# Kernel tuning notes

Measured on AMD Instinct MI355X. Metric: run time of the kernel, lower is better.

The kernel has to match this reference:

```python
import jax
import jax.numpy as jnp
from jax import lax

D_MODEL = 2048
BATCH = 4
SEQ = 2048
DEPTH = 2
DEC_BATCH = 128
DEC_SEQ = 1
PAST_LEN = 16384

N_GROUPS = 4
G_WIDTH = D_MODEL // N_GROUPS
A_CONV = 3
RET_HEADS = 4
RET_DK = G_WIDTH // RET_HEADS
RET_DV = G_WIDTH // RET_HEADS
RET_CHUNK = 128
ROPE_BASE = 10000.0
RWKV_HEAD = 64
RWKV_HEADS = G_WIDTH // RWKV_HEAD
W_LORA = 64
A_LORA = 64
G_LORA = 128
SHIFT_W = 3 * G_WIDTH + W_LORA + A_LORA + G_LORA
RWKV_GN_EPS = 64e-5
D_CONV = 31
N_MEM = 256
XA_HEADS = 4
XA_HD = D_MODEL // XA_HEADS
D_FF = 4 * D_MODEL
A_COLS = 3 * G_WIDTH
B_COLS = 4 * G_WIDTH
C_COLS = SHIFT_W
D_COLS = 2 * G_WIDTH
P_IN = A_COLS + B_COLS + C_COLS + D_COLS
EPS = 1e-6


def rmsnorm(x, g):
    xf = x.astype(jnp.float32)
    y = xf * lax.rsqrt(jnp.mean(xf * xf, axis=-1, keepdims=True) + EPS)
    return (y * g.astype(jnp.float32)).astype(x.dtype)


def layernorm_lastdim(x, eps):
    xf = x.astype(jnp.float32)
    mu = jnp.mean(xf, axis=-1, keepdims=True)
    var = jnp.mean(jnp.square(xf - mu), axis=-1, keepdims=True)
    return (xf - mu) * lax.rsqrt(var + eps)


def causal_dwconv(x_ext, w):
    return lax.conv_general_dilated(x_ext, w[:, None, :].astype(x_ext.dtype), window_strides=(1,), padding='VALID', dimension_numbers=('NWC', 'WIO', 'NWC'), feature_group_count=x_ext.shape[-1])


def rotary(x, pos):
    d = x.shape[-1]
    inv = ROPE_BASE ** (-jnp.arange(0, d, 2, dtype=jnp.float32) / d)
    ang = pos.astype(jnp.float32)[:, None] * inv[None, :]
    cos = jnp.cos(ang)[None, :, None, :]
    sin = jnp.sin(ang)[None, :, None, :]
    x1, x2 = jnp.split(x.astype(jnp.float32), 2, axis=-1)
    return jnp.concatenate([x1 * cos - x2 * sin, x2 * cos + x1 * sin], axis=-1)


def retention_log_decay():
    return jnp.log1p(-jnp.exp2(-5.0 - jnp.arange(RET_HEADS, dtype=jnp.float32)))


def retention_chunk(S, qkv, lg):
    q, k, v = qkv
    L = q.shape[1]
    idx = jnp.arange(L, dtype=jnp.float32)
    diff = idx[:, None] - idx[None, :]
    dmat = jnp.where(diff[None] >= 0, jnp.exp(lg[:, None, None] * jnp.maximum(diff, 0.0)[None]), 0.0)
    scores = jnp.einsum('bihd,bjhd->bhij', q, k) * dmat[None]
    inner = jnp.einsum('bhij,bjhe->bihe', scores, v)
    q_dec = jnp.exp(lg[None, :] * (idx[:, None] + 1.0))
    cross = jnp.einsum('bihd,bhde->bihe', q, S) * q_dec[None, :, :, None]
    k_dec = jnp.exp(lg[None, :] * (L - 1.0 - idx[:, None]))
    S_new = jnp.exp(lg * L)[None, :, None, None] * S + jnp.einsum('bjhd,bjhe->bhde', k * k_dec[None, :, :, None], v)
    return S_new, inner + cross


def retention(q, k, v, S0):
    B, L, H, _ = q.shape
    C = RET_CHUNK if L % RET_CHUNK == 0 else L
    n = L // C
    def to_chunks(t):
        return t.reshape(B, n, C, H, t.shape[-1]).swapaxes(0, 1)
    lg = retention_log_decay()
    S, out = lax.scan(lambda S, c: retention_chunk(S, c, lg), S0, (to_chunks(q), to_chunks(k), to_chunks(v)))
    return out.swapaxes(0, 1).reshape(B, L, H, -1), S


def wkv7_scan(S0, r, w, k, v, kk, a):
    def step(S, inp):
        r_t, w_t, k_t, v_t, kk_t, a_t = inp
        sa = jnp.einsum('bhij,bhj->bhi', S, -kk_t)
        S = S * w_t[:, :, None, :] + sa[..., None] * (kk_t * a_t)[:, :, None, :] + v_t[..., None] * k_t[:, :, None, :]
        return S, jnp.einsum('bhij,bhj->bhi', S, r_t)
    def tm(t):
        return jnp.moveaxis(t, 1, 0)
    S, out = lax.scan(step, S0, (tm(r), tm(w), tm(k), tm(v), tm(kk), tm(a)))
    return jnp.moveaxis(out, 0, 1), S


def token_mixers(h, st, p, pos0):
    st_a, st_ret, st_shift, st_wkv, st_d = st
    B, L, _ = h.shape
    f32 = jnp.float32
    dt = h.dtype
    proj = h @ p['w_in']
    pa, pb, pc, pd = jnp.split(proj, [A_COLS, A_COLS + B_COLS, A_COLS + B_COLS + C_COLS], axis=-1)

    a_b, a_c, a_h = jnp.split(pa, 3, axis=-1)
    u = a_c * a_h
    u_ext = jnp.concatenate([st_a.astype(u.dtype), u], axis=1)
    y_a = a_b * causal_dwconv(u_ext, p['conv_a_w'])
    new_a = u_ext[:, -(A_CONV - 1):]

    q, k, v, g = jnp.split(pb, 4, axis=-1)
    pos = pos0 + jnp.arange(L)
    q = rotary(q.reshape(B, L, RET_HEADS, RET_DK), pos)
    k = rotary(k.reshape(B, L, RET_HEADS, RET_DK), pos) * (RET_DK ** -0.5)
    v = v.reshape(B, L, RET_HEADS, RET_DV).astype(f32)
    o_b, new_ret = retention(q, k, v, st_ret.astype(f32))
    y_b = jax.nn.silu(g.astype(f32)) * layernorm_lastdim(o_b, EPS).reshape(B, L, G_WIDTH)

    prev = jnp.concatenate([st_shift[:, None, :].astype(pc.dtype), pc[:, :-1]], axis=1)
    xs = pc + (prev - pc) * p['mu_c']
    new_shift = pc[:, -1]
    r, kc, vc, wl, al, gl = jnp.split(xs, [G_WIDTH, 2 * G_WIDTH, 3 * G_WIDTH, 3 * G_WIDTH + W_LORA, 3 * G_WIDTH + W_LORA + A_LORA], axis=-1)
    w = -jax.nn.softplus(-(p['w0'] + jnp.tanh(wl) @ p['w2'])) - 0.5
    decay = jnp.exp(-jnp.exp(w.astype(f32)))
    a = jax.nn.sigmoid((p['a0'] + al @ p['a2']).astype(f32))
    gate = (jax.nn.sigmoid(gl) @ p['g2']).astype(f32)
    def hs(t):
        return t.astype(f32).reshape(B, L, RWKV_HEADS, RWKV_HEAD)
    kk = hs(kc * p['k_k'])
    kk = kk / jnp.maximum(jnp.sqrt(jnp.sum(kk * kk, axis=-1, keepdims=True)), 1e-12)
    a4 = hs(a)
    k4 = hs(kc.astype(f32) * (1.0 + (a - 1.0) * p['k_a'].astype(f32)))
    r4 = hs(r)
    v4 = hs(vc)
    o_c, new_wkv = wkv7_scan(st_wkv.astype(f32), r4, hs(decay), k4, v4, kk, a4)
    o_c = layernorm_lastdim(o_c, RWKV_GN_EPS).reshape(B, L, G_WIDTH) * p['lnx_g'].astype(f32) + p['lnx_b'].astype(f32)
    bonus = jnp.sum(r4 * k4 * p['r_k'].astype(f32).reshape(RWKV_HEADS, RWKV_HEAD), axis=-1, keepdims=True) * v4
    y_c = (o_c + bonus.reshape(B, L, G_WIDTH)) * gate

    d1, d2 = jnp.split(pd, 2, axis=-1)
    u_d = d1 * jax.nn.sigmoid(d2)
    ud_ext = jnp.concatenate([st_d.astype(u_d.dtype), u_d], axis=1)
    c = causal_dwconv(ud_ext, p['conv_d_w']) + p['conv_d_b']
    c = layernorm_lastdim(c, EPS) * p['ln_d_g'].astype(f32) + p['ln_d_b'].astype(f32)
    y_d = jax.nn.silu(c)
    new_d = ud_ext[:, -(D_CONV - 1):]

    y = jnp.concatenate([y_a.astype(dt), y_b.astype(dt), y_c.astype(dt), y_d.astype(dt)], axis=-1) @ p['w_out']
    new_st = (new_a.astype(st_a.dtype), new_ret.astype(st_ret.dtype), new_shift.astype(st_shift.dtype), new_wkv.astype(st_wkv.dtype), new_d.astype(st_d.dtype))
    return y, new_st


def memory_kv(mem, p):
    B, M, _ = mem.shape
    mn = rmsnorm(mem, p['g_mem'])
    mk = (mn @ p['wk_x']).reshape(B, M, XA_HEADS, XA_HD)
    mv = (mn @ p['wv_x']).reshape(B, M, XA_HEADS, XA_HD)
    return mk, mv


def cross_attention(h, mk, mv, p):
    B, L, _ = h.shape
    q = (h @ p['wq_x']).reshape(B, L, XA_HEADS, XA_HD)
    s = jnp.einsum('blhd,bmhd->bhlm', q.astype(jnp.float32), mk.astype(jnp.float32)) * (XA_HD ** -0.5)
    pr = jax.nn.softmax(s, axis=-1)
    o = jnp.einsum('bhlm,bmhd->blhd', pr, mv.astype(jnp.float32)).reshape(B, L, D_MODEL)
    return o.astype(h.dtype) @ p['wo_x']


def trunk_layer(x, mk, mv, st, p, pos0):
    y, new_st = token_mixers(rmsnorm(x, p['g_mix']), st, p, pos0)
    x = x + y
    x = x + cross_attention(rmsnorm(x, p['g_xa']), mk, mv, p)
    hm = rmsnorm(x, p['g_mlp'])
    x = x + jnp.square(jax.nn.relu(hm @ p['w_up'])) @ p['w_down']
    return x, new_st


def setup_inputs(seed: int = 0) -> dict:
    key = jax.random.key(seed)
    ks = iter(jax.random.split(key, 48))
    def nrm(shape, scale):
        return jax.random.normal(next(ks), shape, jnp.float32) * scale
    def unif(shape, lo, hi):
        return lo + (hi - lo) * jax.random.uniform(next(ks), shape, jnp.float32)
    G = G_WIDTH
    return {
        'x_prompt': nrm((BATCH, SEQ, D_MODEL), 1.0),
        'x_sample': nrm((DEC_BATCH, DEC_SEQ, D_MODEL), 1.0),
        'mem_prompt': nrm((BATCH, N_MEM, D_MODEL), 1.0),
        'state_conv_a': nrm((DEPTH, DEC_BATCH, A_CONV - 1, G), 1.0),
        'state_ret': nrm((DEPTH, DEC_BATCH, RET_HEADS, RET_DK, RET_DV), 1.0),
        'state_shift': nrm((DEPTH, DEC_BATCH, SHIFT_W), 1.0),
        'state_wkv': nrm((DEPTH, DEC_BATCH, RWKV_HEADS, RWKV_HEAD, RWKV_HEAD), 0.5),
        'state_conv_d': nrm((DEPTH, DEC_BATCH, D_CONV - 1, G), 1.0),
        'cache_mem_k': nrm((DEPTH, DEC_BATCH, N_MEM, XA_HEADS, XA_HD), 1.0),
        'cache_mem_v': nrm((DEPTH, DEC_BATCH, N_MEM, XA_HEADS, XA_HD), 1.0),
        'g_mix': 1.0 + nrm((DEPTH, D_MODEL), 0.02),
        'w_in': nrm((DEPTH, D_MODEL, P_IN), D_MODEL ** -0.5),
        'conv_a_w': nrm((DEPTH, A_CONV, G), A_CONV ** -0.5),
        'mu_c': unif((DEPTH, SHIFT_W), 0.0, 1.0),
        'w0': unif((DEPTH, G), -6.0, -1.0),
        'w2': nrm((DEPTH, W_LORA, G), 0.5 * W_LORA ** -0.5),
        'a0': nrm((DEPTH, G), 0.1),
        'a2': nrm((DEPTH, A_LORA, G), A_LORA ** -0.5),
        'g2': nrm((DEPTH, G_LORA, G), G_LORA ** -0.5),
        'k_k': 1.0 + nrm((DEPTH, G), 0.1),
        'k_a': 1.0 + nrm((DEPTH, G), 0.1),
        'r_k': nrm((DEPTH, G), 0.1),
        'lnx_g': 1.0 + nrm((DEPTH, G), 0.02),
        'lnx_b': nrm((DEPTH, G), 0.02),
        'conv_d_w': nrm((DEPTH, D_CONV, G), D_CONV ** -0.5),
# ... rest of the reference not shown
```

## Files before the change

### kernel.hip

```cpp
#include <hip/hip_runtime.h>
#include <cstdio>
#include <cstdint>
namespace pg8 {
#define PG8_LAS __attribute__((address_space(3)))
typedef unsigned short bf16_t;
typedef short bf16x8 __attribute__((ext_vector_type(8)));
typedef float f32x4 __attribute__((ext_vector_type(4)));
typedef unsigned u32x4 __attribute__((ext_vector_type(4)));
constexpr int BM = 256, BK = 64, HALF = 128, HTB = HALF * BK * 2  , STAGE_BYTES = 8 * HTB, NXCD = 8, WGM = 8;

__host__ __device__ __forceinline__ int lds_byte(int r, int c) { const int st = (r >> 4) * 2 + (c >> 5), rr = r & 15, cc = c & 31, ob = rr * 64 + cc * 2; return st * 1024 + (ob ^ (((ob >> 9) & 1) << 5)); }
__host__ __device__ __forceinline__ void stage_rc(int b, int& R, int& C) { const int st = b / 1024, sb = b % 1024, swz = sb ^ (((sb >> 9) & 1) << 5); R = (st >> 1) * 16 + swz / 64; C = (st & 1) * 32 + (swz % 64) / 2; }
__host__ __device__ __forceinline__ int perm32(int rho) { const int n = rho >> 4, i = rho & 15; return 8 * (i >> 2) + 4 * n + (i & 3); }

struct Unit { int pm, pn; };
struct Gemm { const bf16_t* A; const bf16_t* Bt; int M, N, K, lda, ldb; size_t ksb; };

struct StaticOrder {
    int nM, nN, nwg, G, c;
    __host__ __device__ void init(int M, int N, int G_, int c_) { nM = M / BM; nN = N / BM; nwg = nM * nN; G = G_; c = c_; }
    __host__ __device__ bool next(int i, Unit& u) const {
        const long L = (long)i * G + c; if (L >= nwg) return false;
        int wgid = (int)L; { const int q = nwg / NXCD, r = nwg % NXCD, xcd = wgid % NXCD, off = wgid / NXCD; wgid = (xcd < r ? xcd * (q + 1) : r * (q + 1) + (xcd - r) * q) + off; }
        const int nig = WGM * nN, gid = wgid / nig, fm = gid * WGM, gsz = (nM - fm) < WGM ? (nM - fm) : WGM;
// ... 144 lines not shown
    O_SHS = O_SHP + (size_t)DEPTH * NB * SHW, O_WKVP = O_SHS + (size_t)DEPTH * NS * SHW, O_WKVS = O_WKVP + (size_t)DEPTH * NB * 8 * 64 * 64,
    O_CDP = O_WKVS + (size_t)DEPTH * NS * 8 * 64 * 64, O_CDS = O_CDP + (size_t)DEPTH * NB * 30 * 512, O_MKP = O_CDS + (size_t)DEPTH * NS * 30 * 512,
    O_MVP = O_MKP + (size_t)DEPTH * MMEM * DM, O_END = O_MVP + (size_t)DEPTH * MMEM * DM;
static_assert(O_END == 56178688, "d_out size");

constexpr size_t MiB = 1u << 20;
constexpr size_t al256(size_t x) { return (x + 255) & ~(size_t)255; }
constexpr size_t WS_CTL = 0, CTL_ZERO_BYTES = 1 * MiB;
constexpr size_t WS_ROPE = 1 * MiB;
constexpr size_t SZ_WIN = (size_t)PIN * DM * 2, SZ_SQ = (size_t)DM * DM * 2, SZ_WUP = (size_t)DFF * DM * 2, SZ_WDN = (size_t)DM * LDU * 2;
constexpr size_t LW_IN = 0, LW_OUT = LW_IN + SZ_WIN, LW_Q = LW_OUT + SZ_SQ, LW_O = LW_Q + SZ_SQ, LW_UP = LW_O + SZ_SQ, LW_DN = LW_UP + SZ_WUP,
    LW_W2 = LW_DN + SZ_WDN, LW_A2 = LW_W2 + 512 * 64 * 2, LW_G2 = LW_A2 + 512 * 64 * 2, LW_STRIDE = LW_G2 + 512 * 128 * 2;
constexpr size_t WS_WL = 4 * MiB;
constexpr size_t WS_WKV = al256(WS_WL + 2 * LW_STRIDE);
constexpr size_t WS_XF = al256(WS_WKV + (size_t)8192 * DM * 2);
constexpr size_t WS_HN = al256(WS_XF + (size_t)MT * DM * 4);
constexpr size_t WS_MN = al256(WS_HN + (size_t)MPAD * DM * 2);
constexpr size_t WS_MK = al256(WS_MN + (size_t)MMEM * DM * 2);
constexpr size_t WS_MVT = al256(WS_MK + (size_t)2 * MMEM * DM * 2);
constexpr size_t WS_P = al256(WS_MVT + (size_t)2 * MMEM * DM * 2);
constexpr size_t WS_YC = al256(WS_P + (size_t)MPAD * PIN * 2);
constexpr size_t WS_Q = al256(WS_YC + (size_t)MT * DM * 2);
constexpr size_t WS_O = al256(WS_Q + (size_t)MT * DM * 2);
constexpr size_t WS_U = al256(WS_O + (size_t)MT * DM * 2);
constexpr size_t WS_RW = al256(WS_U + (size_t)MT * LDU * 2);
constexpr size_t WS_GATE = al256(WS_RW + (size_t)MT * 8 * 896);
constexpr size_t WS_OC = al256(WS_GATE + (size_t)MT * 512 * 4);
constexpr size_t WS_KVT = al256(WS_OC + (size_t)MT * 512 * 4);
constexpr size_t WS_SSQ = al256(WS_KVT + (size_t)16 * 16 * 128 * 128 * 4);
constexpr size_t WS_SPL = al256(WS_SSQ + (size_t)MP * 8 * 4);
constexpr size_t WS_STB = al256(WS_SPL + (size_t)2 * NS * DM * 4);
constexpr size_t WS_CK = al256(WS_STB + (size_t)16 * 16 * 128 * 128 * 2);
constexpr size_t WS_CP = al256(WS_CK + (size_t)4096 * 6912);
constexpr size_t WS_END = al256(WS_CP + (size_t)4096 * 4 * 3072);
static_assert(WS_END < (size_t)1700 * MiB, "d_ws map");
constexpr int CW_BAR = 4096;

constexpr int SCR_BYTES = 147456;
constexpr int MISC_OFF = SCR_BYTES;
constexpr int LDS_BYTES = SCR_BYTES + 1024;

#define GAS __attribute__((address_space(1)))
#define LAS __attribute__((address_space(3)))
typedef unsigned short bf16;
typedef unsigned v4u __attribute__((ext_vector_type(4)));
typedef unsigned v2u __attribute__((ext_vector_type(2)));
typedef float f32x4 __attribute__((ext_vector_type(4)));
typedef float f32x2 __attribute__((ext_vector_type(2)));
typedef short bf16x8 __attribute__((ext_vector_type(8)));
typedef short bf16x4 __attribute__((ext_vector_type(4)));
typedef GAS unsigned gu32;
#define RLX_AGENT __ATOMIC_RELAXED, __HIP_MEMORY_SCOPE_AGENT
#define LDS_WAIT() asm volatile("s_waitcnt lgkmcnt(0)" ::: "memory")
#define VM_WAIT() asm volatile("s_waitcnt vmcnt(0)" ::: "memory")
__device__ __forceinline__ unsigned pk2(float lo, float hi) { return pg8::cvt_pk_bf16(lo, hi); }
__device__ __forceinline__ float bflo(unsigned w) { return __uint_as_float(w << 16); }
__device__ __forceinline__ float bfhi(unsigned w) { return __uint_as_float(w & 0xffff0000u); }
__device__ __forceinline__ float bf1(bf16 h) { return __uint_as_float(((unsigned)h) << 16); }
__device__ __forceinline__ void unpack8(const v4u w, float (&f)[8]) { f[0] = bflo(w.x); f[1] = bfhi(w.x); f[2] = bflo(w.y); f[3] = bfhi(w.y); f[4] = bflo(w.z); f[5] = bfhi(w.z); f[6] = bflo(w.w); f[7] = bfhi(w.w); }
__device__ __forceinline__ void unpack4(const v2u w, float (&f)[4]) { f[0] = bflo(w.x); f[1] = bfhi(w.x); f[2] = bflo(w.y); f[3] = bfhi(w.y); }
__device__ __forceinline__ v4u pack8(const float (&f)[8]) { v4u w; w.x = pk2(f[0], f[1]); w.y = pk2(f[2], f[3]); w.z = pk2(f[4], f[5]); w.w = pk2(f[6], f[7]); return w; }
__device__ __forceinline__ float sigm(float x) { return 1.0f / (1.0f + __expf(-x)); }
__device__ __forceinline__ float wave_sum(float v) {
#pragma unroll
    for (int o = 1; o < 64; o <<= 1) v += __shfl_xor(v, o);
    return v;
}
// ... 69 lines not shown
    }
};
}

struct SEpiBf16 { bf16* O; int ldc; int act; const float* ssq;
    __device__ __forceinline__ void operator()(int row, int col0, f32x4 v, int) const {
        if (ssq) v = v * (1.0f / sqrtf(ssq[row] * (1.0f / 2048.0f) + 1e-6f));
        if (act == 3) {
#pragma unroll
            for (int j = 0; j < 4; ++j) { const float a = fmaxf(v[j], 0.f); v[j] = a * a; } }
        v2u w; w.x = pk2(v[0], v[1]); w.y = pk2(v[2], v[3]); *(v2u*)(O + (size_t)row * ldc + col0) = w; } };
struct SEpiRes { float* X; int ldc; float sc; const float* Xin;
    __device__ __forceinline__ void operator()(int row, int col0, f32x4 v, int) const { *(f32x4*)(X + (size_t)row * ldc + col0) = *(const f32x4*)(Xin + (size_t)row * ldc + col0) + v * sc; } };
struct SEpiPart { float* S; int ldc;
    __device__ __forceinline__ void operator()(int row, int col0, f32x4 v, int kp) const { *(f32x4*)(S + ((size_t)kp * NS + row) * ldc + col0) = v; } };
template <class F> __device__ __forceinline__ void sample_gemm(LAS unsigned char* lds, int tid_in, const bf16* A, int lda, const bf16* Bt, int ntot, int N, int K, int G, int bid, const F& epi, int nks = 1) {
    int tid_ = tid_in; asm volatile("" : "+v"(tid_));
    const int lane = tid_ & 63, wave = __builtin_amdgcn_readfirstlane(tid_ >> 6), fr = lane & 15, fq = lane >> 4;
    const int KS = (K / nks) >> 3, ncu = N / 16;
    LAS f32x4* red = (LAS f32x4*)lds;
    const unsigned voffa = (unsigned)(fr * lda + fq * 8) * 2u, voffb = (unsigned)(fr * 64 + fq * 8) * 2u;
    for (int uu = bid; uu < ncu * nks; uu += G) { const int kp = uu / ncu, u = uu - kp * ncu, kbeg = kp * (K / nks) + wave * KS;
        const char* bp = (const char*)(Bt + ((size_t)(kbeg >> 6) * ntot + u * 16) * 64);
        const char* ap = (const char*)(A + kbeg);
        f32x4 acc[8];
#pragma unroll
        for (int rt = 0; rt < 8; ++rt) acc[rt] = zero4();
        bf16x8 b0[2], a0[2][8], b1[2], a1[2][8];
#define SG_LOAD(bb, aa, kq) do { _Pragma("unroll") for (int s = 0; s < 2; ++s) { bb[s] = *(const bf16x8*)(bp + ((size_t)((kq) >> 6) * ntot * 64 + 32 * s) * 2 + voffb); \
            _Pragma("unroll") for (int rt = 0; rt < 8; ++rt) aa[s][rt] = *(const bf16x8*)(ap + ((size_t)rt * 16 * lda + (kq) + 32 * s) * 2 + voffa); } } while (0)
#define SG_MMA(bb, aa) do { _Pragma("unroll") for (int s = 0; s < 2; ++s) _Pragma("unroll") for (int rt = 0; rt < 8; ++rt) acc[rt] = __builtin_amdgcn_mfma_f32_16x16x32_bf16(bb[s], aa[s][rt], acc[rt], 0, 0, 0); } while (0)
        SG_LOAD(b0, a0, 0);
        for (int k0 = 0; k0 < KS; k0 += 128) {
            SG_LOAD(b1, a1, k0 + 64);
            SG_MMA(b0, a0);
            if (k0 + 128 < KS) SG_LOAD(b0, a0, k0 + 128);
            SG_MMA(b1, a1);
        }
#undef SG_LOAD
#undef SG_MMA
#pragma unroll
        for (int rt = 0; rt < 8; ++rt) red[(wave * 8 + rt) * 64 + lane] = acc[rt];
        __syncthreads();
        f32x4 sum = red[wave * 64 + lane];
#pragma unroll
        for (int ks = 1; ks < 8; ++ks) sum += red[(ks * 8 + wave) * 64 + lane];
        epi(wave * 16 + fr, u * 16 + 4 * fq, sum, kp);
        __syncthreads();
    }
}
#define XB_TMO      128
#define XB_XCNT(j)  (256  + 64 * (j))
#define XB_XSUB(j)  (1280 + 64 * (j))
#define XB_XGEN(j)  (2304 + 64 * (j))
#define XB_TOP      3328
#define XB_TOPGEN   3392
#define XCD_BAR_WORDS 3456
#define XB_SPIN_CAP (1u << 18)

__device__ __forceinline__ unsigned xb_ld(unsigned* p)              { return __hip_atomic_load(p, __ATOMIC_RELAXED, __HIP_MEMORY_SCOPE_AGENT); }
__device__ __forceinline__ unsigned xb_add(unsigned* p, unsigned v) { return __hip_atomic_fetch_add(p, v, __ATOMIC_RELAXED, __HIP_MEMORY_SCOPE_AGENT); }
__device__ __forceinline__ unsigned xb_xcc_id() { return (unsigned)__builtin_amdgcn_s_getreg((3 << 11) | 20) & 0xFu; }
#define XB_SPIN(cond, bar) do { unsigned _sp = 0; while (cond) { __builtin_amdgcn_s_sleep(1); \
    if ((++_sp & 255u) == 0u) { if (xb_ld(&(bar)[XB_TMO])) break; if (_sp > XB_SPIN_CAP) { atomicAdd(&(bar)[XB_TMO], 1u); break; } } } } while (0)

struct XcdBarrier {
    int wave;
    unsigned* bar; unsigned x;
    volatile LAS unsigned* st;
};

// ... 57 lines not shown
    __device__ __forceinline__ const float* in(int i) const { return (const float*)kp[i]; } };
__device__ __forceinline__ Ax mk_ax() { const CAS gcfp* kp = (const CAS gcfp*)__builtin_amdgcn_kernarg_segment_ptr(); asm volatile("" : "+s"(kp)); Ax a; a.kp = kp;
    a.out = (float*)(GAS float*)kp[NIN]; a.ws = (unsigned char*)(GAS unsigned char*)kp[NIN + 1]; return a; }
__device__ __forceinline__ Ctx mk_ctx(LAS unsigned char* lds, int wave_s) { unsigned z = 0u; asm volatile("" : "+v"(z)); int t = wave_s * 64 + (int)__builtin_amdgcn_mbcnt_hi(~0u, __builtin_amdgcn_mbcnt_lo(~0u, z)); Ctx C; C.lds = lds; C.tid = t; C.lane = t & 63; C.wave = __builtin_amdgcn_readfirstlane(t >> 6); C.G = gridDim.x; C.bid = blockIdx.x; return C; }

__device__ __forceinline__ void p0_transpose_item(const float* W, int K, int N, bf16* WT, int ldk, int row_off, LAS float* scr, int item, int lane, const float* gain) {
    const int nblk = N / 64, kb = item / nblk, nb = item - kb * nblk, k0 = 64 * kb, n0 = 64 * nb;
    const int lr = lane >> 4, lc = (lane & 15) * 4;
#pragma unroll 8
    for (int i = 0; i < 16; ++i) { const int kk = 4 * i + lr; const float g = gain ? gain[k0 + kk] : 1.0f; const f32x4 v = *(const f32x4*)(W + (size_t)(k0 + kk) * N + n0 + lc);
        LAS float* d = scr + kk * 65 + lc; d[0] = v.x * g; d[1] = v.y * g; d[2] = v.z * g; d[3] = v.w * g; }
    LDS_WAIT(); asm volatile("" ::: "memory");
    const int c = lane & 7;
#pragma unroll
    for (int j = 0; j < 8; ++j) { const int n = (lane >> 3) + 8 * j; const LAS float* s = scr + (8 * c) * 65 + n;
        v4u o; o.x = pk2(s[0 * 65], s[1 * 65]); o.y = pk2(s[2 * 65], s[3 * 65]); o.z = pk2(s[4 * 65], s[5 * 65]); o.w = pk2(s[6 * 65], s[7 * 65]);
        if (ldk > 0) *(v4u*)(WT + (size_t)(row_off + n0 + n) * ldk + k0 + 8 * c) = o;
        else *(v4u*)(WT + ((size_t)kb * (size_t)(-ldk) + row_off + n0 + n) * 64 + 8 * c) = o; }
    LDS_WAIT(); asm volatile("" ::: "memory");
}
__device__ __forceinline__ void rms_row(const float* xrow, bf16* orow, float* xcopy, int lane) {
    const f32x4* xr = (const f32x4*)xrow + lane;
    f32x4 v[8]; float s = 0.f;
#pragma unroll
    for (int j = 0; j < 8; ++j) { v[j] = xr[64 * j]; s += (v[j].x * v[j].x + v[j].y * v[j].y) + (v[j].z * v[j].z + v[j].w * v[j].w); }
    const float rs = 1.0f / sqrtf(wave_sum(s) * (1.0f / DM) + 1e-6f);
    if (xcopy) {
#pragma unroll
        for (int j = 0; j < 8; ++j) ((f32x4*)xcopy + lane)[64 * j] = v[j]; }
    unsigned long long* o8 = (unsigned long long*)orow + lane;
#pragma unroll
    for (int j = 0; j < 8; ++j) o8[64 * j] = (unsigned long long)pk2(v[j].x * rs, v[j].y * rs) | ((unsigned long long)pk2(v[j].z * rs, v[j].w * rs) << 32);
}
__device__ __forceinline__ void rms_phase(const Ctx& C, const float* X, bf16* HN) {
    const int gw = C.bid * NWAVES + C.wave, NGW = C.G * NWAVES;
    f32x4 v[8], nx[8]; int m = gw;
    if (m < MT) { const f32x4* xr = (const f32x4*)(X + (size_t)m * DM) + C.lane;
#pragma unroll
        for (int j = 0; j < 8; ++j) v[j] = xr[64 * j]; }
    for (; m < MT; m += NGW) {
        const int mn = m + NGW;
        if (mn < MT) { const f32x4* xr = (const f32x4*)(X + (size_t)mn * DM) + C.lane;
#pragma unroll
            for (int j = 0; j < 8; ++j) nx[j] = xr[64 * j]; }
        float s = 0.f;
#pragma unroll
        for (int j = 0; j < 8; ++j) s += (v[j].x * v[j].x + v[j].y * v[j].y) + (v[j].z * v[j].z + v[j].w * v[j].w);
        const float rs = 1.0f / sqrtf(wave_sum(s) * (1.0f / DM) + 1e-6f);
        unsigned long long* o8 = (unsigned long long*)(HN + (size_t)m * DM) + C.lane;
#pragma unroll
        for (int j = 0; j < 8; ++j) o8[64 * j] = (unsigned long long)pk2(v[j].x * rs, v[j].y * rs) | ((unsigned long long)pk2(v[j].z * rs, v[j].w * rs) << 32);
#pragma unroll
        for (int j = 0; j < 8; ++j) v[j] = nx[j];
    }
}
__device__ __forceinline__ void fold_split_rows(const Ctx& C, float* X, const float* S) {
    const int gw = C.bid * NWAVES + C.wave, NGW = C.G * NWAVES;
    for (int r = gw; r < NS; r += NGW) { f32x4* xr = (f32x4*)(X + (size_t)(MP + r) * DM) + C.lane; const f32x4* s0 = (const f32x4*)(S + (size_t)r * DM) + C.lane; const f32x4* s1 = (const f32x4*)(S + (size_t)(NS + r) * DM) + C.lane;
#pragma unroll
        for (int j = 0; j < 8; ++j) xr[64 * j] = xr[64 * j] + (s0[64 * j] + s1[64 * j]); }
    asm volatile("s_waitcnt vmcnt(0)" ::: "memory");
}
__device__ __forceinline__ void final_norm_phase(const Ctx& C, const float* X, const float* g, float* out) {
    const int gw = C.bid * NWAVES + C.wave, NGW = C.G * NWAVES;
    for (int m = gw; m < MT; m += NGW) {
        const f32x4* xr = (const f32x4*)(X + (size_t)m * DM) + C.lane; const f32x4* gr = (const f32x4*)g + C.lane;
        f32x4 v[8]; float s = 0.f;
#pragma unroll
        for (int j = 0; j < 8; ++j) { v[j] = xr[64 * j]; s += (v[j].x * v[j].x + v[j].y * v[j].y) + (v[j].z * v[j].z + v[j].w * v[j].w); }
        const float rs = 1.0f / sqrtf(wave_sum(s) * (1.0f / DM) + 1e-6f);
        f32x4* orow = (f32x4*)(out + (size_t)m * DM) + C.lane;
#pragma unroll
        for (int j = 0; j < 8; ++j) orow[64 * j] = v[j] * rs * gr[64 * j];
    }
}
#ifndef LATE_EXTRA
#define LATE_EXTRA 0
#endif
struct TDesc { const float* W; const float* gain; bf16* WT; int K, N, ldk, row_off, item; };
__device__ __forceinline__ TDesc p0_desc(const Ax& a, int it, int G) {
    constexpr int I_IN = 32 * 100, I_SQ = 32 * 32, I_UP = 32 * 128, I_DN = 128 * 32, I_L64 = 8, I_L128 = 16;
    constexpr int PER_LAYER = I_IN + 5 * I_SQ + I_UP + I_DN + 2 * I_L64 + I_L128;
// ... 731 lines not shown
    float mx = -3.0e38f;
#pragma unroll
    for (int jt = 0; jt < 16; ++jt) mx = fmaxf(mx, fmaxf(fmaxf(sc[jt][0], sc[jt][1]), fmaxf(sc[jt][2], sc[jt][3])));
    mx = fmaxf(mx, __shfl_xor(mx, 16)); mx = fmaxf(mx, __shfl_xor(mx, 32));
    const float scale = 0.04419417382415922f; float sum = 0.f;
    bf16x8 pf[8];
#pragma unroll
    for (int s = 0; s < 8; ++s) { float p[8];
#pragma unroll
        for (int j = 0; j < 4; ++j) { p[j] = __expf((sc[2 * s][j] - mx) * scale); p[4 + j] = __expf((sc[2 * s + 1][j] - mx) * scale); }
        sum += ((p[0] + p[1]) + (p[2] + p[3])) + ((p[4] + p[5]) + (p[6] + p[7]));
        const v4u w = pack8(p); pf[s] = __builtin_bit_cast(bf16x8, w); }
    sum += __shfl_xor(sum, 16); sum += __shfl_xor(sum, 32); const float inv = 1.0f / sum;
#pragma unroll
    for (int p = 0; p < 4; ++p) {
        __syncthreads(); XV_STORE(); __syncthreads();
        if (p < 3) XV_LOAD(p + 1);
#pragma unroll
        for (int et = 0; et < 8; ++et) { f32x4 s4 = zero4(); const LAS bf16* vp = SB + (et * 16 + fr) * XV_RS + 4 * fq;
#pragma unroll
            for (int s = 0; s < 8; ++s) { const v2u lo = *(const LAS v2u*)(vp + 32 * s), hi = *(const LAS v2u*)(vp + 32 * s + 16); const v4u w = (v4u){lo.x, lo.y, hi.x, hi.y};
                s4 = __builtin_amdgcn_mfma_f32_16x16x32_bf16(__builtin_bit_cast(bf16x8, w), pf[s], s4, 0, 0, 0); }
            v2u w; w.x = pk2(s4[0] * inv, s4[1] * inv); w.y = pk2(s4[2] * inv, s4[3] * inv);
            *(v2u*)(O + row * DM + h * 512 + p * 128 + et * 16 + 4 * fq) = w;
            __builtin_amdgcn_sched_barrier(0); }
    }
    __syncthreads();
#undef XK_LOAD
#undef XK_STORE
#undef XV_LOAD
#undef XV_STORE
}
__device__ __forceinline__ void xattn_sample_item(const Ctx& C, const Ax& a, int l, int item) {
    const bf16* Q = (const bf16*)(a.ws + WS_Q); bf16* O = (bf16*)(a.ws + WS_O);
    const int n = item >> 2, h = item & 3, lane = C.lane, w = C.wave;
    LAS float* red = (LAS float*)C.lds; LAS float* part = red + 64;
    float q[8]; { const float* s0 = (const float*)(a.ws + WS_SPL) + (size_t)n * DM + h * 512 + 4 * lane; const float* s1 = s0 + (size_t)NS * DM;
                  const f32x4 a0 = *(const f32x4*)s0 + *(const f32x4*)s1, a1 = *(const f32x4*)(s0 + 256) + *(const f32x4*)(s1 + 256);
                  q[0] = a0.x; q[1] = a0.y; q[2] = a0.z; q[3] = a0.w; q[4] = a1.x; q[5] = a1.y; q[6] = a1.z; q[7] = a1.w; }
    const size_t base = ((((size_t)l * NS + n) * 256 + 32 * w) * 4 + h) * 512 + 4 * lane;
    const float* kp = a.in(I_CMK) + base; const float* vp = a.in(I_CMV) + base;
#define XS_LOAD(buf0, buf1, ptr, k8) do { _Pragma("unroll") for (int j = 0; j < 8; ++j) { buf0[j] = __builtin_nontemporal_load((const f32x4*)((ptr) + (size_t)((k8) * 8 + j) * 2048)); buf1[j] = __builtin_nontemporal_load((const f32x4*)((ptr) + (size_t)((k8) * 8 + j) * 2048 + 256)); } } while (0)
#define XS_DOT(buf0, buf1, k8) do { _Pragma("unroll") for (int j = 0; j < 8; ++j) { float d = (buf0[j].x * q[0] + buf0[j].y * q[1]) + (buf0[j].z * q[2] + buf0[j].w * q[3]) + (buf1[j].x * q[4] + buf1[j].y * q[5]) + (buf1[j].z * q[6] + buf1[j].w * q[7]); \
        d = rowsum16(d); d += __shfl_xor(d, 16); d += __shfl_xor(d, 32); if (lane == (k8) * 8 + j) myscore = d; } } while (0)
#define XS_ACC(buf0, buf1, k8) do { _Pragma("unroll") for (int j = 0; j < 8; ++j) { const float pj = __builtin_bit_cast(float, __builtin_amdgcn_readlane(__builtin_bit_cast(int, p), (k8) * 8 + j)); o0 += pj * buf0[j]; o1 += pj * buf1[j]; } } while (0)
    float myscore = 0.f;
    f32x4 xa0[8], xa1[8], xb0[8], xb1[8];
    XS_LOAD(xa0, xa1, kp, 0);
    XS_LOAD(xb0, xb1, kp, 1); XS_DOT(xa0, xa1, 0);
    XS_LOAD(xa0, xa1, kp, 2); XS_DOT(xb0, xb1, 1);
    XS_LOAD(xb0, xb1, kp, 3); XS_DOT(xa0, xa1, 2);
    XS_LOAD(xa0, xa1, vp, 0); XS_DOT(xb0, xb1, 3);
    const float scale = 0.04419417382415922f;
    float mx = wave_max(lane < 32 ? myscore : -3.0e38f); if (lane == 0) red[w] = mx; __syncthreads();
    mx = red[0];
#pragma unroll
    for (int i = 1; i < 8; ++i) mx = fmaxf(mx, red[i]);
    const float p = lane < 32 ? __expf((myscore - mx) * scale) : 0.f;
    const float ps = wave_sum(p); if (lane == 0) red[8 + w] = ps;
    f32x4 o0 = zero4(), o1 = zero4();
    XS_LOAD(xb0, xb1, vp, 1); XS_ACC(xa0, xa1, 0);
    XS_LOAD(xa0, xa1, vp, 2); XS_ACC(xb0, xb1, 1);
    XS_LOAD(xb0, xb1, vp, 3); XS_ACC(xa0, xa1, 2);
    XS_ACC(xb0, xb1, 3);
#undef XS_LOAD
#undef XS_DOT
#undef XS_ACC
    *(LAS f32x4*)(part + w * 512 + 4 * lane) = o0; *(LAS f32x4*)(part + w * 512 + 256 + 4 * lane) = o1;
    __syncthreads();
    float tot = 0.f;
#pragma unroll
    for (int i = 0; i < 8; ++i) tot += red[8 + i];
    { const int d = C.tid; float s = 0.f;
#pragma unroll
      for (int i = 0; i < 8; ++i) s += part[i * 512 + d];
      O[(size_t)(MP + n) * DM + h * 512 + d] = (bf16)(pk2(s / tot, 0.f) & 0xffffu); }
    __syncthreads();
}

#ifndef PHASE_MASK
#define PHASE_MASK 0xffffffffu
#endif
#define PM(k) ((PHASE_MASK >> (k)) & 1u)
#ifndef DUP_SUB
#define DUP_SUB 0u
#endif
#define REP(k) for (int rep_ = 0; rep_ < 1 + (int)((DUP_SUB >> (k)) & 1u); ++rep_)
#ifndef DUP_MASK
#define DUP_MASK 0
#endif
#ifndef MK_ONE_LAUNCH
#define MK_ONE_LAUNCH 1
#endif
constexpr int PH_PER_LAYER = 14, NPH = 1 + DEPTH * PH_PER_LAYER;
__global__ void __launch_bounds__(NWAVES * 64, 2) fwd_kernel(Args args) {
    extern __shared__ __attribute__((aligned(16))) unsigned char lds_raw[];
    LAS unsigned char* const lds = (LAS unsigned char*)lds_raw;
    const int wave_s = __builtin_amdgcn_readfirstlane((int)threadIdx.x >> 6);
    volatile LAS unsigned* MISC = (volatile LAS unsigned*)(lds + MISC_OFF);
    for (int u = threadIdx.x; u < (LDS_BYTES - MISC_OFF) / 4; u += NWAVES * 64) ((LAS unsigned*)(lds + MISC_OFF))[u] = 0u;
    __syncthreads();
    XcdBarrier bar; bar.bar = (unsigned*)(args.ws + WS_CTL) + CW_BAR; bar.x = 0; bar.st = nullptr;
    if (MK_ONE_LAUNCH) bar = xcd_barrier_post((unsigned*)(args.ws + WS_CTL) + CW_BAR, MISC + 8);
    bar.wave = wave_s;
    const int lo = args.ph_lo, hi = args.ph_hi;
#define IN(k) (lo <= (k) && (k) < hi)
#define SEAM(k) do { if (MK_ONE_LAUNCH && IN((k) + 1)) xcd_barrier(bar); } while (0)
#define SEAM2(k) do { if (MK_ONE_LAUNCH && IN((k) + 2)) xcd_barrier(bar); } while (0)
#define PHASE_CTX const Ctx C = mk_ctx(lds, wave_s); const Ax a = mk_ax(); unsigned char* const ws = a.ws; const int G = C.G, bid = C.bid; (void)ws; (void)G; (void)bid; \
// ... 22 lines not shown
#endif
            if ((bid >> 3) & 1) { if (PM(8)) REP(8) for (int it = bid * NWAVES + C.wave; it < NS * 4; it += G * NWAVES) ret_sample_witem(C, a, l, it); __syncthreads(); }
            if (PM(4)) REP(4) for (int it = bid; it < 256; it += G) ad_prompt_item(C, a, l, it);
            if (PM(5)) REP(5) for (int it = bid; it < 256; it += G) ret_pass1_item(C, a, it);
            if (PM(6)) REP(6) for (int it = bid; it < 256; it += G) rwkv_prep_item(C, a, l, it);
            if (PM(6)) for (int it = bid - 64; it >= 0 && it < 4; it += G) rwkv_prep_item(C, a, l, 256 + it);
            if (PM(7)) REP(7) for (int it = G - 1 - bid; it < NS; it += G) ad_sample_item(C, a, l, it);
            if (!((bid >> 3) & 1)) { if (PM(8)) REP(8) for (int it = bid * NWAVES + C.wave; it < NS * 4; it += G * NWAVES) ret_sample_witem(C, a, l, it); }
            __syncthreads();
            SEAM(pb + 1);
        }
        if (IN(pb + 2)) { PHASE_CTX;
            if ((bid >> 3) & 1) { if (PM(10)) REP(10) for (int it = bid * NWAVES + C.wave; it < NS * 16; it += G * NWAVES) rwkv_sample_witem(C, a, l, it); }
            if (PM(9)) REP(9) for (int it = bid * NWAVES + C.wave; it < 4096; it += G * NWAVES) wkv_chunk_witem(C, a, it);
            if (!((bid >> 3) & 1)) { if (PM(10)) REP(10) for (int it = bid * NWAVES + C.wave; it < NS * 16; it += G * NWAVES) rwkv_sample_witem(C, a, l, it); }
            if (PM(11)) ret_prefix_phase(C, a, l);
            SEAM(pb + 2);
        }
        if (IN(pb + 3)) { PHASE_CTX; const int hg = G / 2;
            if (PM(22)) REP(22) for (int it = bid; it < 128; it += (bid < hg ? hg : 1 << 20)) wkv_seq_item(C, a, l, it);
            if (PM(11)) REP(11) if (bid >= hg || G < 2) for (int it = bid - hg; it < 256; it += G - hg) ret_pass2_item(C, a, l, it);
            SEAM(pb + 3);
        }
        if (IN(pb + 4)) { PHASE_CTX;
            if (PM(12)) REP(12) rwkv_post_phase(C, a, l);
            SEAM(pb + 4);
        }
        if (IN(pb + 5)) { PHASE_CTX; const unsigned char* wl = ws + WS_WL + (size_t)l * LW_STRIDE;
            pg8::Gemm g{YC, (const bf16*)(wl + LW_OUT), MP, DM, DM, DM, 64, (size_t)DM * 128}; pg8::StaticOrder S; S.init(MP, DM, G, bid); pg8::EpiRes E{XF, DM, ((DUP_MASK >> 5) & 1) ? 0.5f : 1.0f, (l == 0 && !((DUP_MASK >> 5) & 1)) ? a.in(I_XP) : (const float*)XF};
            if (PM(15)) pg8::gemm_phase<pg8::EpiRes, pg8::StaticOrder, true, true>(lds, g, S, E, C.tid);
            if (PM(20)) sample_gemm(lds, C.tid, YC + (size_t)MP * DM, DM, (const bf16*)(wl + LW_OUT), DM, DM, DM, G, bid, SEpiRes{XF + (size_t)MP * DM, DM, ((DUP_MASK >> 5) & 1) ? 0.5f : 1.0f, (l == 0 && !((DUP_MASK >> 5) & 1)) ? a.in(I_XS) : (const float*)(XF + (size_t)MP * DM)});
            SEAM(pb + 5);
        }
        if (IN(pb + 6)) { PHASE_CTX; if (PM(21)) REP(21) rms_phase(C, XF, HN); SEAM(pb + 6);
#ifdef XBAR_PROBE
            if (MK_ONE_LAUNCH) for (int i_ = 0; i_ < XBAR_PROBE; ++i_) xcd_barrier(bar);
#endif
        }
        if (IN(pb + 7)) { PHASE_CTX; const unsigned char* wl = ws + WS_WL + (size_t)l * LW_STRIDE;
            pg8::Gemm g{HN, (const bf16*)(wl + LW_Q), MP, DM, DM, DM, 64, (size_t)DM * 128}; pg8::StaticOrder S; S.init(MP, DM, G, bid); pg8::EpiBf16A<0> E{QB, DM, nullptr};
            if (PM(16)) REP(16) pg8::gemm_phase<pg8::EpiBf16A<0>, pg8::StaticOrder, true, true>(lds, g, S, E, C.tid);
            if (PM(20)) sample_gemm(lds, C.tid, HN + (size_t)MP * DM, DM, (const bf16*)(wl + LW_Q), DM, DM, DM, G, bid, SEpiPart{(float*)(ws + WS_SPL), DM}, 2);
            SEAM(pb + 7);
        }
        if (IN(pb + 8)) { PHASE_CTX;
            { const int g3 = (bid >> 3) % 3;
              if (g3 == 0) { if (PM(13)) REP(13) for (int it = bid; it < 256; it += G) xattn_prompt_unit(C, a, l, it); }
              if (PM(14)) REP(14) for (int it = bid; it < NS * 4; it += 2 * G) xattn_sample_item(C, a, l, it);
              if (g3 == 1) { if (PM(13)) REP(13) for (int it = bid; it < 256; it += G) xattn_prompt_unit(C, a, l, it); }
              if (PM(14)) REP(14) for (int it = bid + G; it < NS * 4; it += 2 * G) xattn_sample_item(C, a, l, it);
              if (g3 == 2) { if (PM(13)) REP(13) for (int it = bid; it < 256; it += G) xattn_prompt_unit(C, a, l, it); } }
            SEAM(pb + 8);
        }
        if (IN(pb + 9)) { PHASE_CTX; const unsigned char* wl = ws + WS_WL + (size_t)l * LW_STRIDE;
            pg8::Gemm g{OB, (const bf16*)(wl + LW_O), MP, DM, DM, DM, 64, (size_t)DM * 128}; pg8::StaticOrder S; S.init(MP, DM, G, bid); pg8::EpiRes E{XF, DM, ((DUP_MASK >> 9) & 1) ? 0.5f : 1.0f, XF};
            if (PM(17)) pg8::gemm_phase<pg8::EpiRes, pg8::StaticOrder, true, true>(lds, g, S, E, C.tid);
            if (PM(20)) sample_gemm(lds, C.tid, OB + (size_t)MP * DM, DM, (const bf16*)(wl + LW_O), DM, DM, DM, G, bid, SEpiRes{XF + (size_t)MP * DM, DM, ((DUP_MASK >> 9) & 1) ? 0.5f : 1.0f, XF + (size_t)MP * DM});
            SEAM(pb + 9);
        }
        if (IN(pb + 10)) { PHASE_CTX; if (PM(21)) REP(21) rms_phase(C, XF, HN); SEAM(pb + 10); }
        if (IN(pb + 11)) { PHASE_CTX; const unsigned char* wl = ws + WS_WL + (size_t)l * LW_STRIDE;
            pg8::Gemm g{HN, (const bf16*)(wl + LW_UP), MP, DFF, DM, DM, 64, (size_t)DFF * 128}; pg8::StaticOrder S; S.init(MP, DFF, G, bid); pg8::EpiBf16A<3> E{UB, LDU, nullptr};
            if (PM(18)) REP(18) pg8::gemm_phase<pg8::EpiBf16A<3>, pg8::StaticOrder, true, true>(lds, g, S, E, C.tid);
            if (PM(20)) sample_gemm(lds, C.tid, HN + (size_t)MP * DM, DM, (const bf16*)(wl + LW_UP), DFF, DFF, DM, G, bid, SEpiBf16{UB + (size_t)MP * LDU, LDU, 3, nullptr});
            SEAM(pb + 11);
        }
        if (IN(pb + 12)) { PHASE_CTX; const unsigned char* wl = ws + WS_WL + (size_t)l * LW_STRIDE;
            pg8::Gemm g{UB, (const bf16*)(wl + LW_DN), MP, DM, DFF, LDU, 64, (size_t)DM * 128}; pg8::StaticOrder S; S.init(MP, DM, G, bid); pg8::EpiRes E{XF, DM, ((DUP_MASK >> 12) & 1) ? 0.5f : 1.0f, XF};
            if (PM(19)) pg8::gemm_phase<pg8::EpiRes, pg8::StaticOrder, true, true>(lds, g, S, E, C.tid);
            if (PM(20)) sample_gemm(lds, C.tid, UB + (size_t)MP * LDU, LDU, (const bf16*)(wl + LW_DN), DM, DM, DFF, G, bid, SEpiPart{(float*)(ws + WS_SPL), DM}, 2);
            SEAM(pb + 12);
        }
        if (IN(pb + 13)) { PHASE_CTX;
            fold_split_rows(C, XF, (const float*)(ws + WS_SPL));
            if (!PM(21)) {} else if (l + 1 < DEPTH) REP(21) rms_phase(C, XF, HN); else final_norm_phase(C, XF, a.in(I_GFIN), a.out + O_YP);
            SEAM(pb + 13);
        }
    }
#undef IN
#undef SEAM
#undef SEAM2
#undef PHASE_CTX
}

extern "C" void kernel_launch(void* const* d_in, const int* in_sizes, int n_in, void* d_out, int out_size, void* d_ws, size_t ws_size, hipStream_t stream) {
    static int grid = 0;
    if (grid == 0) {
        if (n_in != NIN || (size_t)out_size != O_END || ws_size < WS_END) { fprintf(stderr, "kernel_launch: unexpected shapes (n_in %d, out %d, ws %zu); nothing launched\n", n_in, out_size, ws_size); grid = -1; return; }
        int dev = 0, cus = 0, per_cu = 0;
        if (hipGetDevice(&dev) != hipSuccess || hipDeviceGetAttribute(&cus, hipDeviceAttributeMultiprocessorCount, dev) != hipSuccess) { grid = -1; return; }
        if (hipFuncSetAttribute((const void*)fwd_kernel, hipFuncAttributeMaxDynamicSharedMemorySize, LDS_BYTES) != hipSuccess) { fprintf(stderr, "kernel_launch: hipFuncSetAttribute failed\n"); grid = -1; return; }
        if (hipOccupancyMaxActiveBlocksPerMultiprocessor(&per_cu, (const void*)fwd_kernel, NWAVES * 64, LDS_BYTES) != hipSuccess || per_cu < 1) { fprintf(stderr, "kernel_launch: occupancy query reports %d\n", per_cu); }
        (void)hipGetLastError();
        grid = cus;
    }
    if (grid < 0) return;
    if (hipMemsetAsync((char*)d_ws + WS_CTL, 0, CTL_ZERO_BYTES, stream) != hipSuccess) return;
    Args a{};
    for (int i = 0; i < NIN; ++i) a.in[i] = (const float*)d_in[i];
    a.out = (float*)d_out; a.ws = (unsigned char*)d_ws;
#if MK_ONE_LAUNCH
    a.ph_lo = 0; a.ph_hi = NPH;
    hipLaunchKernelGGL(fwd_kernel, dim3(grid), dim3(NWAVES * 64), LDS_BYTES, stream, a);
#else
#ifndef NPH_RUN
#define NPH_RUN NPH
#endif
    for (int ph = 0; ph < NPH_RUN; ++ph) { a.ph_lo = ph; a.ph_hi = ph + 1; hipLaunchKernelGGL(fwd_kernel, dim3(grid), dim3(NWAVES * 64), LDS_BYTES, stream, a);
// ... 5 lines not shown
```

Before: 3.026 ms.

## Pad sample-path activation buffers and pin schedule in sample GEMM loop

Decode-sample rows of the normed hidden, cross-attention output and FFN up buffers move into separate workspace buffers with row strides padded by 128 elements. This is meant to avoid channel or bank conflicts when the sample GEMM loads A rows at power-of-two strides. Scheduling barriers are also placed around the load and MFMA stages of the sample GEMM loop so the compiler keeps the software-pipelined order. The change also adds optional duplicate GEMM calls gated by DUP_SUB bits for experiments. It costs extra workspace and adds a branch in the rms writer.

```diff
diff --git a/kernel.hip b/kernel.hip
--- a/kernel.hip
+++ b/kernel.hip
@@ -200,7 +200,11 @@
 constexpr size_t WS_STB = al256(WS_SPL + (size_t)2 * NS * DM * 4);
 constexpr size_t WS_CK = al256(WS_STB + (size_t)16 * 16 * 128 * 128 * 2);
 constexpr size_t WS_CP = al256(WS_CK + (size_t)4096 * 6912);
-constexpr size_t WS_END = al256(WS_CP + (size_t)4096 * 4 * 3072);
+constexpr int DMS = DM + 128, LDUS = LDU + 128;
+constexpr size_t WS_HNS = al256(WS_CP + (size_t)4096 * 4 * 3072);
+constexpr size_t WS_OS = al256(WS_HNS + (size_t)NS * DMS * 2);
+constexpr size_t WS_US = al256(WS_OS + (size_t)NS * DMS * 2);
+constexpr size_t WS_END = al256(WS_US + (size_t)NS * LDUS * 2);
 static_assert(WS_END < (size_t)1700 * MiB, "d_ws map");
 constexpr int CW_BAR = 4096;
 
@@ -336,11 +340,16 @@
 #define SG_MMA(bb, aa) do { _Pragma("unroll") for (int s = 0; s < 2; ++s) _Pragma("unroll") for (int rt = 0; rt < 8; ++rt) acc[rt] = __builtin_amdgcn_mfma_f32_16x16x32_bf16(bb[s], aa[s][rt], acc[rt], 0, 0, 0); } while (0)
         SG_LOAD(b0, a0, 0);
         for (int k0 = 0; k0 < KS; k0 += 128) {
+            __builtin_amdgcn_sched_barrier(0);
             SG_LOAD(b1, a1, k0 + 64);
+            __builtin_amdgcn_sched_barrier(0);
             SG_MMA(b0, a0);
+            __builtin_amdgcn_sched_barrier(0);
             if (k0 + 128 < KS) SG_LOAD(b0, a0, k0 + 128);
+            __builtin_amdgcn_sched_barrier(0);
             SG_MMA(b1, a1);
         }
+        __builtin_amdgcn_sched_barrier(0);
 #undef SG_LOAD
 #undef SG_MMA
 #pragma unroll
@@ -464,7 +473,7 @@
 #pragma unroll
     for (int j = 0; j < 8; ++j) o8[64 * j] = (unsigned long long)pk2(v[j].x * rs, v[j].y * rs) | ((unsigned long long)pk2(v[j].z * rs, v[j].w * rs) << 32);
 }
-__device__ __forceinline__ void rms_phase(const Ctx& C, const float* X, bf16* HN) {
+__device__ __forceinline__ void rms_phase(const Ctx& C, const float* X, bf16* HN, bf16* HNS) {
     const int gw = C.bid * NWAVES + C.wave, NGW = C.G * NWAVES;
     f32x4 v[8], nx[8]; int m = gw;
     if (m < MT) { const f32x4* xr = (const f32x4*)(X + (size_t)m * DM) + C.lane;
@@ -479,7 +488,7 @@
 #pragma unroll
         for (int j = 0; j < 8; ++j) s += (v[j].x * v[j].x + v[j].y * v[j].y) + (v[j].z * v[j].z + v[j].w * v[j].w);
         const float rs = 1.0f / sqrtf(wave_sum(s) * (1.0f / DM) + 1e-6f);
-        unsigned long long* o8 = (unsigned long long*)(HN + (size_t)m * DM) + C.lane;
+        unsigned long long* o8 = (unsigned long long*)((HNS && m >= MP) ? HNS + (size_t)(m - MP) * DMS : HN + (size_t)m * DM) + C.lane;
 #pragma unroll
         for (int j = 0; j < 8; ++j) o8[64 * j] = (unsigned long long)pk2(v[j].x * rs, v[j].y * rs) | ((unsigned long long)pk2(v[j].z * rs, v[j].w * rs) << 32);
 #pragma unroll
@@ -1277,7 +1286,7 @@
 #undef XV_STORE
 }
 __device__ __forceinline__ void xattn_sample_item(const Ctx& C, const Ax& a, int l, int item) {
-    const bf16* Q = (const bf16*)(a.ws + WS_Q); bf16* O = (bf16*)(a.ws + WS_O);
+    bf16* O = (bf16*)(a.ws + WS_OS);
     const int n = item >> 2, h = item & 3, lane = C.lane, w = C.wave;
     LAS float* red = (LAS float*)C.lds; LAS float* part = red + 64;
     float q[8]; { const float* s0 = (const float*)(a.ws + WS_SPL) + (size_t)n * DM + h * 512 + 4 * lane; const float* s1 = s0 + (size_t)NS * DM;
@@ -1319,7 +1328,7 @@
     { const int d = C.tid; float s = 0.f;
 #pragma unroll
       for (int i = 0; i < 8; ++i) s += part[i * 512 + d];
-      O[(size_t)(MP + n) * DM + h * 512 + d] = (bf16)(pk2(s / tot, 0.f) & 0xffffu); }
+      O[(size_t)n * DMS + h * 512 + d] = (bf16)(pk2(s / tot, 0.f) & 0xffffu); }
     __syncthreads();
 }
 
@@ -1408,7 +1417,7 @@
             if (PM(20)) sample_gemm(lds, C.tid, YC + (size_t)MP * DM, DM, (const bf16*)(wl + LW_OUT), DM, DM, DM, G, bid, SEpiRes{XF + (size_t)MP * DM, DM, ((DUP_MASK >> 5) & 1) ? 0.5f : 1.0f, (l == 0 && !((DUP_MASK >> 5) & 1)) ? a.in(I_XS) : (const float*)(XF + (size_t)MP * DM)});
             SEAM(pb + 5);
         }
-        if (IN(pb + 6)) { PHASE_CTX; if (PM(21)) REP(21) rms_phase(C, XF, HN); SEAM(pb + 6);
+        if (IN(pb + 6)) { PHASE_CTX; if (PM(21)) REP(21) rms_phase(C, XF, HN, (bf16*)(ws + WS_HNS)); SEAM(pb + 6);
 #ifdef XBAR_PROBE
             if (MK_ONE_LAUNCH) for (int i_ = 0; i_ < XBAR_PROBE; ++i_) xcd_barrier(bar);
 #endif
@@ -1416,7 +1425,7 @@
         if (IN(pb + 7)) { PHASE_CTX; const unsigned char* wl = ws + WS_WL + (size_t)l * LW_STRIDE;
             pg8::Gemm g{HN, (const bf16*)(wl + LW_Q), MP, DM, DM, DM, 64, (size_t)DM * 128}; pg8::StaticOrder S; S.init(MP, DM, G, bid); pg8::EpiBf16A<0> E{QB, DM, nullptr};
             if (PM(16)) REP(16) pg8::gemm_phase<pg8::EpiBf16A<0>, pg8::StaticOrder, true, true>(lds, g, S, E, C.tid);
-            if (PM(20)) sample_gemm(lds, C.tid, HN + (size_t)MP * DM, DM, (const bf16*)(wl + LW_Q), DM, DM, DM, G, bid, SEpiPart{(float*)(ws + WS_SPL), DM}, 2);
+            if (PM(20)) { sample_gemm(lds, C.tid, (const bf16*)(ws + WS_HNS), DMS, (const bf16*)(wl + LW_Q), DM, DM, DM, G, bid, SEpiPart{(float*)(ws + WS_SPL), DM}, 2); if ((DUP_SUB >> 24) & 1u) { const Ctx C2 = mk_ctx(lds, wave_s); sample_gemm(lds, C2.tid, (const bf16*)(ws + WS_HNS), DMS, (const bf16*)(wl + LW_Q), DM, DM, DM, G, bid, SEpiPart{(float*)(ws + WS_SPL), DM}, 2); } }
             SEAM(pb + 7);
         }
         if (IN(pb + 8)) { PHASE_CTX;
@@ -1431,25 +1440,25 @@
         if (IN(pb + 9)) { PHASE_CTX; const unsigned char* wl = ws + WS_WL + (size_t)l * LW_STRIDE;
             pg8::Gemm g{OB, (const bf16*)(wl + LW_O), MP, DM, DM, DM, 64, (size_t)DM * 128}; pg8::StaticOrder S; S.init(MP, DM, G, bid); pg8::EpiRes E{XF, DM, ((DUP_MASK >> 9) & 1) ? 0.5f : 1.0f, XF};
             if (PM(17)) pg8::gemm_phase<pg8::EpiRes, pg8::StaticOrder, true, true>(lds, g, S, E, C.tid);
-            if (PM(20)) sample_gemm(lds, C.tid, OB + (size_t)MP * DM, DM, (const bf16*)(wl + LW_O), DM, DM, DM, G, bid, SEpiRes{XF + (size_t)MP * DM, DM, ((DUP_MASK >> 9) & 1) ? 0.5f : 1.0f, XF + (size_t)MP * DM});
+            if (PM(20)) sample_gemm(lds, C.tid, (const bf16*)(ws + WS_OS), DMS, (const bf16*)(wl + LW_O), DM, DM, DM, G, bid, SEpiRes{XF + (size_t)MP * DM, DM, ((DUP_MASK >> 9) & 1) ? 0.5f : 1.0f, XF + (size_t)MP * DM});
             SEAM(pb + 9);
         }
-        if (IN(pb + 10)) { PHASE_CTX; if (PM(21)) REP(21) rms_phase(C, XF, HN); SEAM(pb + 10); }
+        if (IN(pb + 10)) { PHASE_CTX; if (PM(21)) REP(21) rms_phase(C, XF, HN, (bf16*)(ws + WS_HNS)); SEAM(pb + 10); }
         if (IN(pb + 11)) { PHASE_CTX; const unsigned char* wl = ws + WS_WL + (size_t)l * LW_STRIDE;
             pg8::Gemm g{HN, (const bf16*)(wl + LW_UP), MP, DFF, DM, DM, 64, (size_t)DFF * 128}; pg8::StaticOrder S; S.init(MP, DFF, G, bid); pg8::EpiBf16A<3> E{UB, LDU, nullptr};
             if (PM(18)) REP(18) pg8::gemm_phase<pg8::EpiBf16A<3>, pg8::StaticOrder, true, true>(lds, g, S, E, C.tid);
-            if (PM(20)) sample_gemm(lds, C.tid, HN + (size_t)MP * DM, DM, (const bf16*)(wl + LW_UP), DFF, DFF, DM, G, bid, SEpiBf16{UB + (size_t)MP * LDU, LDU, 3, nullptr});
+            if (PM(20)) { sample_gemm(lds, C.tid, (const bf16*)(ws + WS_HNS), DMS, (const bf16*)(wl + LW_UP), DFF, DFF, DM, G, bid, SEpiBf16{(bf16*)(ws + WS_US), LDUS, 3, nullptr}); if ((DUP_SUB >> 23) & 1u) { const Ctx C2 = mk_ctx(lds, wave_s); sample_gemm(lds, C2.tid, (const bf16*)(ws + WS_HNS), DMS, (const bf16*)(wl + LW_UP), DFF, DFF, DM, G, bid, SEpiBf16{(bf16*)(ws + WS_US), LDUS, 3, nullptr}); } }
             SEAM(pb + 11);
         }
         if (IN(pb + 12)) { PHASE_CTX; const unsigned char* wl = ws + WS_WL + (size_t)l * LW_STRIDE;
             pg8::Gemm g{UB, (const bf16*)(wl + LW_DN), MP, DM, DFF, LDU, 64, (size_t)DM * 128}; pg8::StaticOrder S; S.init(MP, DM, G, bid); pg8::EpiRes E{XF, DM, ((DUP_MASK >> 12) & 1) ? 0.5f : 1.0f, XF};
             if (PM(19)) pg8::gemm_phase<pg8::EpiRes, pg8::StaticOrder, true, true>(lds, g, S, E, C.tid);
-            if (PM(20)) sample_gemm(lds, C.tid, UB + (size_t)MP * LDU, LDU, (const bf16*)(wl + LW_DN), DM, DM, DFF, G, bid, SEpiPart{(float*)(ws + WS_SPL), DM}, 2);
+            if (PM(20)) { sample_gemm(lds, C.tid, (const bf16*)(ws + WS_US), LDUS, (const bf16*)(wl + LW_DN), DM, DM, DFF, G, bid, SEpiPart{(float*)(ws + WS_SPL), DM}, 2); if ((DUP_SUB >> 25) & 1u) { const Ctx C2 = mk_ctx(lds, wave_s); sample_gemm(lds, C2.tid, (const bf16*)(ws + WS_US), LDUS, (const bf16*)(wl + LW_DN), DM, DM, DFF, G, bid, SEpiPart{(float*)(ws + WS_SPL), DM}, 2); } }
             SEAM(pb + 12);
         }
         if (IN(pb + 13)) { PHASE_CTX;
             fold_split_rows(C, XF, (const float*)(ws + WS_SPL));
-            if (!PM(21)) {} else if (l + 1 < DEPTH) REP(21) rms_phase(C, XF, HN); else final_norm_phase(C, XF, a.in(I_GFIN), a.out + O_YP);
+            if (!PM(21)) {} else if (l + 1 < DEPTH) REP(21) rms_phase(C, XF, HN, nullptr); else final_norm_phase(C, XF, a.in(I_GFIN), a.out + O_YP);
             SEAM(pb + 13);
         }
     }
```

After: 2.978 ms. No clear change (-1.6%).
